# Performance work log

Hardware: AMD Instinct MI355X
Metric: run time of the kernel (lower is better)

Reference implementation:

```python
"""Hybrid bidirectional encoder trunk (1 layer) with parallel, gated token-mixer branches.

Layer:
  x = x + 1/2 * SwiGLU_1(RMSNorm(x))                      (macaron first half-step)
  h = RMSNorm(x)
  [q | k | v | f | g_a | g_b] = h @ W_in                   (single combined input projection)
  y_a = WindowGQA(q, k, v; per-head sink, shared T5 bias) @ W_a   (branch A -> D_MODEL)
  y_b = Re(FFT2_{pos, group-ch}(f)) @ W_b                  (branch B -> D_MODEL)
  x = x + (sigmoid(g_a) * y_a + sigmoid(g_b) * y_b) @ W_out
  x = x + 1/2 * SwiGLU_2(RMSNorm(x))                      (macaron second half-step)
out = RMSNorm_final(x)

Inputs: x (BATCH, SEQ, D_MODEL) float32 plus parameters (layer-stacked with leading DEPTH axis,
except the relative-position bias table which is shared by all layers).
Output: (BATCH, SEQ, D_MODEL).
"""
import jax, jax.numpy as jnp
from jax import lax
import numpy as np

D_MODEL = 1024
BATCH = 8
SEQ = 2048
DEPTH = 1

N_HEADS = 8
N_KV = 2
GQ = N_HEADS // N_KV
HD = 64
Q_WIDTH = N_HEADS * HD
KV_WIDTH = N_KV * HD
WINDOW = 128
BLK = 128
N_FGROUPS = 4
FG_DIM = 128
F_WIDTH = N_FGROUPS * FG_DIM
N_BUCKETS = 32
MAX_DIST = 128
D_FF = 2816
EPS = 1e-6
NEG = -1e30
IN_WIDTH = Q_WIDTH + 2 * KV_WIDTH + F_WIDTH + 2 * D_MODEL


def _rms(x, g):
    xf = x.astype(jnp.float32)
    y = xf * lax.rsqrt(jnp.mean(xf * xf, axis=-1, keepdims=True) + EPS)
    return (y * g.astype(jnp.float32)).astype(x.dtype)


def _swiglu(h, w_up, w_down):
    gate, up = jnp.split(h @ w_up, 2, axis=-1)
    return (jax.nn.silu(gate) * up) @ w_down


def _t5_bucket_and_rel():
    """Static relative offsets (key - query) inside a 3-block key window and their T5 buckets."""
    rel = (np.arange(3 * BLK)[None, :] - BLK) - np.arange(BLK)[:, None]
    half = N_BUCKETS // 2
    max_exact = half // 2
    ret = (rel > 0).astype(np.int32) * half
    n = np.abs(rel)
    n_safe = np.maximum(n, 1).astype(np.float32)
    large = max_exact + (np.log(n_safe / max_exact) / np.log(MAX_DIST / max_exact)
                         * (half - max_exact)).astype(np.int32)
    large = np.minimum(large, half - 1)
    bucket = ret + np.where(n < max_exact, n, large)
    return rel, bucket.astype(np.int32)


def _window_attention(q, k, v, sink, rel_bias):
    B, S = q.shape[0], q.shape[1]
    nb = S // BLK
    qb = q.reshape(B, nb, BLK, N_KV, GQ, HD).astype(jnp.float32)
    pad = ((0, 0), (BLK, BLK), (0, 0))
    kp = jnp.pad(k, pad).reshape(B, nb + 2, BLK, N_KV, HD)
    vp = jnp.pad(v, pad).reshape(B, nb + 2, BLK, N_KV, HD)

    def win(t):
        return jnp.concatenate([t[:, :-2], t[:, 1:-1], t[:, 2:]], axis=2).astype(jnp.float32)

    kw, vw = win(kp), win(vp)
    s = jnp.einsum('bnqkgd,bnjkd->bnkgqj', qb, kw) * (HD ** -0.5)

    rel, bucket = _t5_bucket_and_rel()
    bias = rel_bias.astype(jnp.float32)[bucket]
    bias = jnp.transpose(bias, (2, 0, 1)).reshape(N_KV, GQ, BLK, 3 * BLK)
    key_idx = np.arange(nb)[:, None] * BLK - BLK + np.arange(3 * BLK)[None, :]
    mask = (np.abs(rel) <= WINDOW)[None] & ((key_idx >= 0) & (key_idx < S))[:, None, :]
    mask = jnp.asarray(mask)[None, :, None, None]
    s = jnp.where(mask, s + bias, NEG)

    sk = sink.astype(jnp.float32).reshape(1, 1, N_KV, GQ, 1, 1)
    m = jnp.maximum(s.max(axis=-1, keepdims=True), sk)
    p = jnp.exp(s - m)
    w = p / (p.sum(axis=-1, keepdims=True) + jnp.exp(sk - m))
    o = jnp.einsum('bnkgqj,bnjkd->bnqkgd', w, vw)
    return o.reshape(B, S, Q_WIDTH).astype(q.dtype)


def _fourier_mix(f):
    B, S = f.shape[0], f.shape[1]
    fg = f.astype(jnp.float32).reshape(B, S, N_FGROUPS, FG_DIM)
    y = jnp.fft.fft2(fg, axes=(1, 3), norm="ortho").real
    return y.reshape(B, S, F_WIDTH).astype(f.dtype)


def setup_inputs(seed: int = 0) -> dict:
    key = jax.random.key(seed)
    ks = jax.random.split(key, 20)
    f32 = jnp.float32

    def w(k, shape, fan_in):
        return jax.random.normal(k, shape, f32) * (fan_in ** -0.5)

    def gain(k, shape):
        return 1.0 + 0.02 * jax.random.normal(k, shape, f32)

    return {
        "x": jax.random.normal(ks[0], (BATCH, SEQ, D_MODEL), f32),
        "g_ffn1": gain(ks[1], (DEPTH, D_MODEL)),
        "w_up1": w(ks[2], (DEPTH, D_MODEL, 2 * D_FF), D_MODEL),
        "w_down1": w(ks[3], (DEPTH, D_FF, D_MODEL), D_FF),
        "g_mix": gain(ks[4], (DEPTH, D_MODEL)),
        "w_in": w(ks[5], (DEPTH, D_MODEL, IN_WIDTH), D_MODEL),
        "b_gate": 0.01 * jax.random.normal(ks[6], (DEPTH, 2 * D_MODEL), f32),
        "sink": 0.5 * jax.random.normal(ks[7], (DEPTH, N_HEADS), f32),
        "rel_bias": 0.5 * jax.random.normal(ks[8], (N_BUCKETS, N_HEADS), f32),
        "w_branch_a": w(ks[9], (DEPTH, Q_WIDTH, D_MODEL), Q_WIDTH),
        "w_branch_b": w(ks[10], (DEPTH, F_WIDTH, D_MODEL), F_WIDTH),
        "w_out": w(ks[11], (DEPTH, D_MODEL, D_MODEL), D_MODEL),
        "g_ffn2": gain(ks[12], (DEPTH, D_MODEL)),
        "w_up2": w(ks[13], (DEPTH, D_MODEL, 2 * D_FF), D_MODEL),
        "w_down2": w(ks[14], (DEPTH, D_FF, D_MODEL), D_FF),
        "g_final": gain(ks[15], (D_MODEL,)),
    }


def reference(x, g_ffn1, w_up1, w_down1, g_mix, w_in, b_gate, sink, rel_bias,
              w_branch_a, w_branch_b, w_out, g_ffn2, w_up2, w_down2, g_final):
    o_q = Q_WIDTH
    o_k = o_q + KV_WIDTH
    o_v = o_k + KV_WIDTH
    o_f = o_v + F_WIDTH
    for l in range(DEPTH):
        x = x + 0.5 * _swiglu(_rms(x, g_ffn1[l]), w_up1[l], w_down1[l])
        h = _rms(x, g_mix[l])
        z = h @ w_in[l]
        q, k, v = z[..., :o_q], z[..., o_q:o_k], z[..., o_k:o_v]
        f = z[..., o_v:o_f]
        gates = jax.nn.sigmoid(z[..., o_f:] + b_gate[l])
        gate_a, gate_b = gates[..., :D_MODEL], gates[..., D_MODEL:]
        y_a = _window_attention(q, k, v, sink[l], rel_bias) @ w_branch_a[l]
        y_b = _fourier_mix(f) @ w_branch_b[l]
        x = x + (gate_a * y_a + gate_b * y_b) @ w_out[l]
        x = x + 0.5 * _swiglu(_rms(x, g_ffn2[l]), w_up2[l], w_down2[l])
    return _rms(x, g_final)
```

## Files before the change

### kernel.hip

```cpp
#include <hip/hip_runtime.h>
#include <cstdio>
#include <cstdint>
#include <cmath>

#define LAS __attribute__((address_space(3)))
#define GAS __attribute__((address_space(1)))
typedef unsigned short bf16_t;
typedef short bf16x8 __attribute__((ext_vector_type(8)));
typedef float f32x4 __attribute__((ext_vector_type(4)));
typedef float f32x16 __attribute__((ext_vector_type(16)));
typedef unsigned u32x4 __attribute__((ext_vector_type(4)));
typedef float f32x2_t __attribute__((ext_vector_type(2)));
typedef __bf16 bf16x2_t __attribute__((ext_vector_type(2)));
typedef short s16x4 __attribute__((ext_vector_type(4)));

constexpr int DM = 1024, NB = 8, SEQ = 2048, MTOK = NB * SEQ, DFF = 2816, NUP = 2 * DFF, INW = 3328;
constexpr int KAB = 1536;
constexpr float LOG2E = 1.4426950408889634f;
constexpr float QSCALE = 0.125f * LOG2E;
constexpr float RMS_EPS = 1e-6f;

__device__ __forceinline__ unsigned cvtpk(float lo, float hi) { f32x2_t v = {lo, hi}; bf16x2_t b = __builtin_convertvector(v, bf16x2_t); return __builtin_bit_cast(unsigned, b); }
__device__ __forceinline__ u32x4 pack8(f32x4 a, f32x4 b) { u32x4 w; w.x = cvtpk(a[0], a[1]); w.y = cvtpk(a[2], a[3]); w.z = cvtpk(b[0], b[1]); w.w = cvtpk(b[2], b[3]); return w; }
#ifndef WT_STORES
// ... 183 lines not shown
                    f32x4 x0 = *(const f32x4*)(xin + off), x1 = *(const f32x4*)(xin + off + 4);
                    x0 = x0 + acc[ai][bj][m][0] * alpha; x1 = x1 + acc[ai][bj][m][1] * alpha;
                    st16f(xout + off, x0); st16f(xout + off + 4, x1);
                    ss += (x0[0] * x0[0] + x0[1] * x0[1]) + (x0[2] * x0[2] + x0[3] * x0[3]) + (x1[0] * x1[0] + x1[1] * x1[1]) + (x1[2] * x1[2] + x1[3] * x1[3]);
                    if (XB) st16(XB + off, pack8(x0, x1));
                }
                ss += __shfl_xor(ss, 16); ss += __shfl_xor(ss, 32);
                if (fq == 0) P[rl * 4 + wc] = ss;
            }
        asm volatile("s_waitcnt lgkmcnt(0)" ::: "memory"); __builtin_amdgcn_s_barrier(); asm volatile("" ::: "memory");
        const int tid = wid * 64 + lane;
        if (tid < 256) { const f32x4 p = *(const LAS f32x4*)(P + tid * 4); RSo[(size_t)(u.pm * 256 + tid) * 4 + u.pn] = (p[0] + p[1]) + (p[2] + p[3]); }
    }
};
struct EpiWin {
    static constexpr bool AFTER_DRAIN = false; static constexpr int MID_T = -1;
    const float* RS; const float* bg; bf16_t* QKV; bf16_t* FT; bf16_t* GATES;
    __device__ __forceinline__ void mid(Acc&, const Unit&, int, int, int, int) const {}
    __device__ __forceinline__ void operator()(const Acc& acc, const Unit& u, int wr, int wc, int fr, int fq) const {
        asm volatile("" : "+v"(fr), "+v"(fq));
        if (u.pn < 3) {
            const int row0 = u.pm * 256 + wr * 64 + fr, col0 = u.pn * 256 + wc * 32 + 8 * fq;
#pragma unroll
            for (int ai = 0; ai < 2; ++ai)
#pragma unroll
                for (int m = 0; m < 4; ++m) { const int row = row0 + ai * 128 + m * 16; const float r = row_rinv(RS, row);
#pragma unroll
                    for (int bj = 0; bj < 2; ++bj) st16(QKV + (size_t)row * 768 + col0 + bj * 128, pack8(acc[ai][bj][m][0] * r, acc[ai][bj][m][1] * r)); }
        } else if (u.pn < 5) {
            f32x4 rt[2][2];
#pragma unroll
            for (int bj = 0; bj < 2; ++bj)
#pragma unroll
                for (int n = 0; n < 2; ++n)
#pragma unroll
                    for (int j = 0; j < 4; ++j) rt[bj][n][j] = row_rinv(RS, u.pm * 256 + bj * 128 + wc * 32 + 8 * fq + 4 * n + j);
            const int b = u.pm >> 3, s0 = (u.pm & 7) * 256 + wc * 32 + 8 * fq;
#pragma unroll
            for (int ai = 0; ai < 2; ++ai)
#pragma unroll
                for (int m = 0; m < 4; ++m) { const int ch = (u.pn - 3) * 256 + ai * 128 + wr * 64 + m * 16 + fr; bf16_t* base = FT + ((size_t)(b * 512 + ch)) * SEQ + s0;
#pragma unroll
                    for (int bj = 0; bj < 2; ++bj) st16(base + bj * 128, pack8(acc[ai][bj][m][0] * rt[bj][0], acc[ai][bj][m][1] * rt[bj][1])); }
        } else {
            const int c0 = (u.pn - 5) * 128 + wc * 32 + 8 * fq, row0 = u.pm * 256 + wr * 64 + fr;
            f32x4 ba[2], bb[2];
#pragma unroll
            for (int n = 0; n < 2; ++n) { ba[n] = *(const f32x4*)(bg + c0 + 4 * n); bb[n] = *(const f32x4*)(bg + DM + c0 + 4 * n); }
#pragma unroll
            for (int ai = 0; ai < 2; ++ai)
#pragma unroll
                for (int m = 0; m < 4; ++m) { const int row = row0 + ai * 128 + m * 16; const float r = row_rinv(RS, row);
                    f32x4 ra[2], gb[2];
#pragma unroll
                    for (int n = 0; n < 2; ++n) { const f32x4 za = acc[ai][0][m][n] * r + ba[n], zb = acc[ai][1][m][n] * r + bb[n];
#pragma unroll
                        for (int j = 0; j < 4; ++j) { const float ea = __builtin_amdgcn_exp2f(-za[j] * LOG2E), eb = __builtin_amdgcn_exp2f(-zb[j] * LOG2E);
                            ra[n][j] = (1.0f + eb) * __builtin_amdgcn_rcpf(1.0f + ea); gb[n][j] = __builtin_amdgcn_rcpf(1.0f + eb); } }
                    st16(GATES + (size_t)row * 2048 + c0, pack8(ra[0], ra[1])); st16(GATES + (size_t)row * 2048 + DM + c0, pack8(gb[0], gb[1])); }
        }
    }
};
struct EpiDft {
    static constexpr bool AFTER_DRAIN = false; static constexpr int MID_T = -1;
    bf16_t* AOPQ; int b;
    __device__ __forceinline__ void mid(Acc&, const Unit&, int, int, int, int) const {}
    __device__ __forceinline__ void operator()(const Acc& acc, const Unit& u, int wr, int wc, int fr, int fq) const {
        asm volatile("" : "+v"(fr), "+v"(fq));
        const int part = u.pm >> 3, k0 = (u.pm & 7) * 256 + wr * 64 + fr;
#pragma unroll
        for (int ai = 0; ai < 2; ++ai)
#pragma unroll
            for (int m = 0; m < 4; ++m) { const int k = k0 + ai * 128 + m * 16; bf16_t* base = AOPQ + ((size_t)(b * SEQ + k)) * KAB + 512 + part * 128 + wc * 32 + 8 * fq;
#pragma unroll
                for (int bj = 0; bj < 2; ++bj) st16(base + (u.pn * 2 + bj) * 256, pack8(acc[ai][bj][m][0], acc[ai][bj][m][1])); }
    }
};
struct EpiGate {
    static constexpr bool AFTER_DRAIN = false; static constexpr int MID_T = 8;
    const bf16_t* GATES; bf16_t* MX;
    __device__ __forceinline__ void scale(Acc& acc, const Unit& u, int wr, int wc, int fr, int fq, int goff) const {
        asm volatile("" : "+v"(fr), "+v"(fq));
#pragma unroll
        for (int ai = 0; ai < 2; ++ai)
#pragma unroll
            for (int m = 0; m < 4; ++m) { const int row = u.pm * 256 + ai * 128 + wr * 64 + m * 16 + fr;
#pragma unroll
                for (int bj = 0; bj < 2; ++bj) { const u32x4 w = *(const u32x4*)(GATES + (size_t)row * 2048 + goff + u.pn * 256 + bj * 128 + wc * 32 + 8 * fq);
                    f32x4 s0, s1; s0[0] = __builtin_bit_cast(float, w.x << 16); s0[1] = __builtin_bit_cast(float, w.x & 0xffff0000u); s0[2] = __builtin_bit_cast(float, w.y << 16); s0[3] = __builtin_bit_cast(float, w.y & 0xffff0000u);
                    s1[0] = __builtin_bit_cast(float, w.z << 16); s1[1] = __builtin_bit_cast(float, w.z & 0xffff0000u); s1[2] = __builtin_bit_cast(float, w.w << 16); s1[3] = __builtin_bit_cast(float, w.w & 0xffff0000u);
                    acc[ai][bj][m][0] = acc[ai][bj][m][0] * s0; acc[ai][bj][m][1] = acc[ai][bj][m][1] * s1; }
                asm volatile("" : "+v"(acc[ai][0][m][0]), "+v"(acc[ai][0][m][1]), "+v"(acc[ai][1][m][0]), "+v"(acc[ai][1][m][1]));
                if (m & 1) asm volatile("" ::: "memory"); }
    }
    __device__ __forceinline__ void mid(Acc& acc, const Unit& u, int wr, int wc, int fr, int fq) const { scale(acc, u, wr, wc, fr, fq, 0); }
    __device__ __forceinline__ void operator()(Acc& acc, const Unit& u, int wr, int wc, int fr, int fq) const {
        scale(acc, u, wr, wc, fr, fq, DM);
#pragma unroll
        for (int ai = 0; ai < 2; ++ai)
#pragma unroll
            for (int m = 0; m < 4; ++m) { const int row = u.pm * 256 + ai * 128 + wr * 64 + m * 16 + fr;
#pragma unroll
                for (int bj = 0; bj < 2; ++bj) st16(MX + (size_t)row * DM + u.pn * 256 + bj * 128 + wc * 32 + 8 * fq, pack8(acc[ai][bj][m][0], acc[ai][bj][m][1])); }
    }
};

namespace att {
constexpr int LDS_K = 0, LDS_V = 49152, LDS_OST = 98304;
__device__ __forceinline__ int crow(int r, int hi) { return (r & 3) + 8 * (r >> 2) + 4 * hi; }
__device__ __forceinline__ int t5_bucket(int rel) {
    const int n = rel < 0 ? -rel : rel; int b;
    if (n < 8) b = n; else if (n < 12) b = 8; else if (n < 16) b = 9; else if (n < 23) b = 10; else if (n < 32) b = 11; else if (n < 46) b = 12; else if (n < 64) b = 13; else if (n < 91) b = 14; else b = 15;
    return b + (rel > 0 ? 16 : 0);
}
__device__ __forceinline__ s16x4 vtr(const LAS unsigned char* p) { typedef short v4i16_t __attribute__((ext_vector_type(4))); return __builtin_bit_cast(s16x4, __builtin_amdgcn_ds_read_tr16_b64_v4i16((LAS v4i16_t*)p)); }
__device__ __forceinline__ unsigned short f2bf(float f) { unsigned u = __builtin_bit_cast(unsigned, f); return (unsigned short)((u + 0x7fffu + ((u >> 16) & 1u)) >> 16); }

__device__ __forceinline__ void attn_unit(LAS unsigned char* ring, LAS float* biasT  , LAS float* wsfAll  , const bf16_t* QKV, bf16_t* AOPQ,
                                          const float* sink, const float* relb, int b, int kvh, int n) {
    const int tid = threadIdx.x, lane = tid & 63, r32 = lane & 31, hi = lane >> 5, wid = __builtin_amdgcn_readfirstlane(tid >> 6);
    for (int t = tid; t < 4 * 257; t += 512) { const int g = t / 257, idx = t - g * 257; biasT[g * 260 + idx] = relb[t5_bucket(idx - 128) * 8 + kvh * 4 + g] * LOG2E; }
    const int tlo = (n == 0) ? 2 : 0, thi = (n == 15) ? 3 : 5;
    const size_t rowb = (size_t)b * SEQ; const int key0 = 128 * (n - 1);
    for (int t = tlo; t <= thi; ++t) {
        const bf16_t* ks = QKV + (rowb + key0 + 64 * t + lane) * 768 + 512 + kvh * 64 + wid * 8;
        __builtin_amdgcn_global_load_lds((const unsigned*)ks, (LAS unsigned*)(ring + LDS_K + t * 8192 + wid * 1024), 16, 0, 0);
        const bf16_t* vs = QKV + (rowb + key0 + 64 * t + 16 * (wid & 3) + (lane >> 2)) * 768 + 640 + kvh * 64 + (wid >> 2) * 32 + (lane & 3) * 8;
        __builtin_amdgcn_global_load_lds((const unsigned*)vs, (LAS unsigned*)(ring + LDS_V + t * 8192 + wid * 1024), 16, 0, 0);
    }
    asm volatile("s_waitcnt vmcnt(0) lgkmcnt(0)" ::: "memory"); __builtin_amdgcn_s_barrier(); asm volatile("" ::: "memory");
    const int g = wid >> 1, h = kvh * 4 + g;
    LAS float* wsf = wsfAll + wid * 64; const LAS float* bT = biasT + g * 260;
    const float sinkl = sink[h] * LOG2E;
    for (int qq = 0; qq < 2; ++qq) {
        const int q0 = (wid & 1) * 64 + 32 * qq, qpos = 128 + q0 + r32;
        const bf16_t* qp = QKV + (rowb + 128 * n + q0 + r32) * 768 + h * 64 + hi * 8;
        bf16x8 qr[4];
#pragma unroll
        for (int d0 = 0; d0 < 4; ++d0) qr[d0] = *(const bf16x8*)(qp + d0 * 16);
        float m_run = sinkl, l_run = hi ? 0.f : 1.f;
        f32x16 o0, o1;
#pragma unroll
        for (int r = 0; r < 16; ++r) { o0[r] = 0.f; o1[r] = 0.f; }
        int t0 = q0 >> 6, t1 = (287 + q0) >> 6; t0 = t0 < tlo ? tlo : t0; t1 = t1 > thi ? thi : t1;
        for (int t = t0; t <= t1; ++t) {
            f32x16 p0, p1;
#pragma unroll
            for (int r = 0; r < 16; ++r) { p0[r] = 0.f; p1[r] = 0.f; }
            const LAS unsigned char* kb = ring + LDS_K + t * 8192 + hi * 1024 + r32 * 16;
#pragma unroll
            for (int d0 = 0; d0 < 4; ++d0) { const bf16x8 k0 = *(const LAS bf16x8*)(kb + d0 * 2048), k1 = *(const LAS bf16x8*)(kb + d0 * 2048 + 512);
                p0 = __builtin_amdgcn_mfma_f32_32x32x16_bf16(k0, qr[d0], p0, 0, 0, 0); p1 = __builtin_amdgcn_mfma_f32_32x32x16_bf16(k1, qr[d0], p1, 0, 0, 0); }
            const int base = 64 * t - qpos + 128;
            float tm = -INFINITY;
#pragma unroll
            for (int r = 0; r < 16; ++r) { const int i0 = base + crow(r, hi), i1 = i0 + 32;
                const int c0 = i0 < 0 ? 0 : (i0 > 256 ? 256 : i0), c1 = i1 < 0 ? 0 : (i1 > 256 ? 256 : i1);
                const float b0 = bT[c0], b1 = bT[c1];
                p0[r] = (i0 >= 0 && i0 <= 256) ? p0[r] + b0 : -INFINITY; p1[r] = (i1 >= 0 && i1 <= 256) ? p1[r] + b1 : -INFINITY;
                tm = fmaxf(tm, fmaxf(p0[r], p1[r])); }
            tm = fmaxf(tm, __shfl_xor(tm, 32));
            const float mn = fmaxf(m_run, tm), alpha = __builtin_amdgcn_exp2f(m_run - mn); m_run = mn;
            float rs = 0.f;
#pragma unroll
            for (int r = 0; r < 16; ++r) { p0[r] = __builtin_amdgcn_exp2f(p0[r] - mn); p1[r] = __builtin_amdgcn_exp2f(p1[r] - mn); rs += p0[r] + p1[r]; }
            l_run = l_run * alpha + rs;
            if (hi == 0) wsf[r32] = alpha;
            asm volatile("s_waitcnt lgkmcnt(0)" ::: "memory");
#pragma unroll
            for (int r = 0; r < 16; ++r) { const float a = wsf[crow(r, hi)]; o0[r] *= a; o1[r] *= a; }
            u32x4 pw[4];
            pw[0] = (u32x4){cvtpk(p0[0], p0[1]), cvtpk(p0[2], p0[3]), cvtpk(p0[4], p0[5]), cvtpk(p0[6], p0[7])};
            pw[1] = (u32x4){cvtpk(p0[8], p0[9]), cvtpk(p0[10], p0[11]), cvtpk(p0[12], p0[13]), cvtpk(p0[14], p0[15])};
            pw[2] = (u32x4){cvtpk(p1[0], p1[1]), cvtpk(p1[2], p1[3]), cvtpk(p1[4], p1[5]), cvtpk(p1[6], p1[7])};
            pw[3] = (u32x4){cvtpk(p1[8], p1[9]), cvtpk(p1[10], p1[11]), cvtpk(p1[12], p1[13]), cvtpk(p1[14], p1[15])};
            const LAS unsigned char* vb = ring + LDS_V + t * 8192 + ((lane >> 4) & 1) * 32 + (lane & 3) * 8 + (4 * hi + ((lane & 15) >> 2)) * 64;
#pragma unroll
            for (int ks = 0; ks < 4; ++ks) {
                const s16x4 l0 = vtr(vb + ks * 1024), h0 = vtr(vb + ks * 1024 + 512), l1 = vtr(vb + 4096 + ks * 1024), h1 = vtr(vb + 4096 + ks * 1024 + 512);
                const bf16x8 v0 = (bf16x8){l0[0], l0[1], l0[2], l0[3], h0[0], h0[1], h0[2], h0[3]}, v1 = (bf16x8){l1[0], l1[1], l1[2], l1[3], h1[0], h1[1], h1[2], h1[3]};
                const bf16x8 pa = __builtin_bit_cast(bf16x8, pw[ks]);
                o0 = __builtin_amdgcn_mfma_f32_32x32x16_bf16(pa, v0, o0, 0, 0, 0); o1 = __builtin_amdgcn_mfma_f32_32x32x16_bf16(pa, v1, o1, 0, 0, 0);
            }
        }
        const float lt = l_run + __shfl_xor(l_run, 32);
        if (hi == 0) wsf[32 + r32] = lt;
        asm volatile("s_waitcnt lgkmcnt(0)" ::: "memory");
        LAS unsigned short* stg = (LAS unsigned short*)(ring + LDS_OST + wid * 4096);
#pragma unroll
        for (int r = 0; r < 16; ++r) { const int orow = crow(r, hi); const float rli = __builtin_amdgcn_rcpf(wsf[32 + orow]);
            stg[orow * 64 + r32] = f2bf(o0[r] * rli); stg[orow * 64 + 32 + r32] = f2bf(o1[r] * rli); }
        asm volatile("s_waitcnt lgkmcnt(0)" ::: "memory");
#pragma unroll
        for (int i = 0; i < 4; ++i) { const int row = i * 8 + (lane >> 3), ch = lane & 7; const u32x4 v = *(const LAS u32x4*)(stg + row * 64 + ch * 8);
            st16(AOPQ + (rowb + 128 * n + q0 + row) * KAB + h * 64 + ch * 8, v); }
        asm volatile("s_waitcnt lgkmcnt(0)" ::: "memory");
    }
}
}

constexpr size_t MiB = 1u << 20;
constexpr size_t WS_CTL = 0, CTL_ZERO_BYTES = 64 * 1024;
constexpr size_t WS_RS = 256 * 1024;
constexpr size_t RS_BYTES = (size_t)MTOK * 4 * 4;
constexpr size_t WS_WUP1 = 2 * MiB;
constexpr size_t WS_WDN1 = WS_WUP1 + 11 * MiB;
constexpr size_t WS_WIN = WS_WDN1 + 11 * MiB / 2;
constexpr size_t WS_WAB = WS_WIN + 13 * MiB / 2;
constexpr size_t WS_WO = WS_WAB + 3 * MiB;
constexpr size_t WS_WUP2 = WS_WO + 2 * MiB;
constexpr size_t WS_WDN2 = WS_WUP2 + 11 * MiB;
constexpr size_t WS_TM = WS_WDN2 + 11 * MiB / 2;
constexpr size_t WS_XB = WS_TM + 16 * MiB;
constexpr size_t WS_ACT = WS_XB + 32 * MiB;
constexpr size_t WS_AFF = WS_ACT;
constexpr size_t WS_QKV = WS_ACT;
constexpr size_t WS_FT = WS_QKV + 24 * MiB;
constexpr size_t WS_MX = WS_ACT;
constexpr size_t WS_GATES = WS_FT + 16 * MiB;
constexpr size_t WS_AOPQ = WS_GATES + 64 * MiB;
constexpr size_t WS_X2 = WS_ACT + 88 * MiB;
constexpr size_t WS_END = WS_AOPQ + 48 * MiB;
static_assert(WS_END <= 256 * MiB && WS_AFF + 88 * MiB <= WS_END && WS_MX + 32 * MiB <= WS_GATES && WS_RS + 4 * RS_BYTES <= WS_WUP1, "d_ws map");
static_assert(WS_X2 + 64 * MiB <= WS_END && WS_X2 >= WS_MX + 32 * MiB, "X2 placement");

constexpr int RING_BYTES = 131072, LDSCTL_OFF = RING_BYTES, MISC_OFF = LDSCTL_OFF + 320, BIAS_OFF = LDSCTL_OFF + 512, WSF_OFF = BIAS_OFF + 4 * 260 * 4, LDS_BYTES = 147456;
static_assert(WSF_OFF + 8 * 64 * 4 <= LDS_BYTES, "LDS map");

#define XB_TMO      128
#define XB_XCNT(j)  (256  + 64 * (j))
#define XB_XSUB(j)  (1280 + 64 * (j))
#define XB_XGEN(j)  (2304 + 64 * (j))
#define XB_TOP      3328
#define XB_TOPGEN   3392
#define XCD_BAR_WORDS 3456
#define XB_SPIN_CAP (1u << 18)
__device__ __forceinline__ unsigned xb_ld(unsigned* p)              { return __hip_atomic_load(p, __ATOMIC_RELAXED, __HIP_MEMORY_SCOPE_AGENT); }
__device__ __forceinline__ unsigned xb_add(unsigned* p, unsigned v) { return __hip_atomic_fetch_add(p, v, __ATOMIC_RELAXED, __HIP_MEMORY_SCOPE_AGENT); }
__device__ __forceinline__ unsigned xb_xcc_id() { return (unsigned)__builtin_amdgcn_s_getreg((3 << 11) | 20) & 0xFu; }
#define XB_SPIN(cond, bar) do { unsigned _sp = 0; while (cond) { __builtin_amdgcn_s_sleep(1); \
    if ((++_sp & 255u) == 0u) { if (xb_ld(&(bar)[XB_TMO])) break; if (_sp > XB_SPIN_CAP) { atomicAdd(&(bar)[XB_TMO], 1u); break; } } } } while (0)
struct XcdBarrier { unsigned* bar; unsigned x; volatile LAS unsigned* st; };
__device__ __forceinline__ XcdBarrier xcd_barrier_post(unsigned* bar, volatile LAS unsigned* st) {
    XcdBarrier b; b.bar = bar; b.x = xb_xcc_id(); b.st = st;
    if (threadIdx.x == 0) (void)xb_add(&bar[XB_XCNT(b.x)], 1u);
    return b;
}
__device__ __forceinline__ void xcd_barrier_complete(unsigned* bar, unsigned x, unsigned& nloc, unsigned& nx) {
    const unsigned G = gridDim.x * gridDim.y * gridDim.z;
    unsigned sum, cnt, mine, sp = 0u;
    for (;;) {
        sum = 0u; cnt = 0u; mine = 0u;
#pragma unroll
        for (unsigned j = 0; j < 16; ++j) { const unsigned c = xb_ld(&bar[XB_XCNT(j)]); sum += c; cnt += (c > 0u) ? 1u : 0u; mine = (j == x) ? c : mine; }
        if (sum == G) break;
        __builtin_amdgcn_s_sleep(1);
        if ((++sp & 255u) == 0u) { if (xb_ld(&bar[XB_TMO])) break; if (sp > XB_SPIN_CAP) { atomicAdd(&bar[XB_TMO], 1u); break; } }
    }
    nloc = mine > 0u ? mine : 1u; nx = cnt > 0u ? cnt : 1u;
}
__device__ __forceinline__ void xcd_barrier(const XcdBarrier& b) {
    asm volatile("s_waitcnt vmcnt(0)" ::: "memory");
    __syncthreads();
    if (threadIdx.x == 0) {
        unsigned* bar = b.bar;
        __builtin_amdgcn_s_waitcnt(0);
        unsigned nloc = b.st[0], nx = b.st[1];
        if (nloc == 0u) { xcd_barrier_complete(bar, b.x, nloc, nx); b.st[0] = nloc; b.st[1] = nx; }
        const unsigned old = xb_add(&bar[XB_XSUB(b.x)], 1u);
        const unsigned gen = old / nloc;
        if (old + 1u == (gen + 1u) * nloc) {
            __builtin_amdgcn_fence(__ATOMIC_RELEASE, "agent");
            asm volatile("s_waitcnt vmcnt(0)" ::: "memory");
            const unsigned og = xb_add(&bar[XB_TOP], 1u);
            const unsigned tg = og / nx;
            if (og + 1u == (tg + 1u) * nx) xb_add(&bar[XB_TOPGEN], 1u);
            else XB_SPIN(xb_ld(&bar[XB_TOPGEN]) == tg, bar);
            __builtin_amdgcn_fence(__ATOMIC_ACQUIRE, "agent");
            xb_add(&bar[XB_XGEN(b.x)], 1u);
            asm volatile("s_waitcnt vmcnt(0)" ::: "memory");
        } else {
            XB_SPIN(xb_ld(&bar[XB_XGEN(b.x)]) == gen, bar);
            __builtin_amdgcn_fence(__ATOMIC_ACQUIRE, "agent");
            asm volatile("s_waitcnt vmcnt(0)" ::: "memory");
        }
    }
    __syncthreads();
}


__device__ __forceinline__ void group_barrier(unsigned* cnt, unsigned target, bool pure, unsigned* tmo) {
    asm volatile("s_waitcnt vmcnt(0)" ::: "memory");
    __syncthreads();
    if (threadIdx.x == 0) {
        if (!pure) { __builtin_amdgcn_fence(__ATOMIC_RELEASE, "agent"); asm volatile("s_waitcnt vmcnt(0)" ::: "memory"); }
        (void)xb_add(cnt, 1u);
        unsigned sp = 0u;
        while (xb_ld(cnt) < target) { __builtin_amdgcn_s_sleep(1); if ((++sp & 255u) == 0u) { if (xb_ld(tmo)) break; if (sp > XB_SPIN_CAP) { atomicAdd(tmo, 1u); break; } } }
        __builtin_amdgcn_fence(__ATOMIC_ACQUIRE, "agent");
        asm volatile("s_waitcnt vmcnt(0)" ::: "memory");
    }
    __syncthreads();
}

__device__ __forceinline__ float wave_sum(float v) {
#pragma unroll
    for (int o = 1; o < 64; o <<= 1) v += __shfl_xor(v, o);
    return v;
}
__device__ __forceinline__ void transpose_item(const float* W, int ldsrc, int srccol0, int k0, const float* gk, float cs, bf16_t* WT, int ldd, int drow0, LAS float* scr, int lane) {
#pragma unroll 8
    for (int i = 0; i < 32; ++i) { const int kk = 2 * i + (lane >> 5); float v = W[(size_t)(k0 + kk) * ldsrc + srccol0 + (lane & 31)]; if (gk) v *= gk[k0 + kk]; scr[kk * 33 + (lane & 31)] = v * cs; }
    asm volatile("s_waitcnt lgkmcnt(0)" ::: "memory");
    const int c = lane & 7;
#pragma unroll
    for (int j = 0; j < 4; ++j) { const int n = (lane >> 3) + 8 * j; const LAS float* s = scr + (8 * c) * 33 + n;
        u32x4 o; o.x = cvtpk(s[0 * 33], s[1 * 33]); o.y = cvtpk(s[2 * 33], s[3 * 33]); o.z = cvtpk(s[4 * 33], s[5 * 33]); o.w = cvtpk(s[6 * 33], s[7 * 33]);
        *(u32x4*)(WT + (size_t)(drow0 + n) * ldd + k0 + 8 * c) = o; }
    asm volatile("s_waitcnt lgkmcnt(0)" ::: "memory");
}
__device__ __forceinline__ int map_up(int rho) { const int pn = rho >> 8, i = rho & 255; return i < 128 ? 128 * pn + i : DFF + 128 * pn + (i - 128); }
__device__ __forceinline__ int map_in(int rho) { if (rho < 1280) return rho; const int t = (rho - 1280) >> 8, i = (rho - 1280) & 255; return i < 128 ? 1280 + 128 * t + i : 2304 + 128 * t + (i - 128); }

struct Args { const float* in[16]; float* out; unsigned char* ws; };

__global__ void __launch_bounds__(512, 2) mega_fwd(Args args) {
    extern __shared__ __attribute__((aligned(16))) unsigned char lds_raw[];
    LAS unsigned char* lds = (LAS unsigned char*)lds_raw;
    volatile LAS unsigned* MISC = (volatile LAS unsigned*)(lds + MISC_OFF);
    const int tid = threadIdx.x, lane = tid & 63, wave = __builtin_amdgcn_readfirstlane(tid >> 6);
    const int G = gridDim.x, bx = blockIdx.x;
    const int vcu = (G % 8 == 0) ? (bx % 8) * (G / 8) + bx / 8 : bx;
    unsigned char* ws = args.ws;
    unsigned* ctl = (unsigned*)(ws + WS_CTL);
    const float* x = args.in[0]; const float* g_ffn1 = args.in[1]; const float* w_up1 = args.in[2]; const float* w_dn1 = args.in[3]; const float* g_mix = args.in[4]; const float* w_in = args.in[5];
    const float* b_gate = args.in[6]; const float* sink = args.in[7]; const float* rel_bias = args.in[8]; const float* w_a = args.in[9]; const float* w_b = args.in[10]; const float* w_o = args.in[11];
    const float* g_ffn2 = args.in[12]; const float* w_up2 = args.in[13]; const float* w_dn2 = args.in[14]; const float* g_final = args.in[15];
    float* out = args.out;
    bf16_t* Wup1 = (bf16_t*)(ws + WS_WUP1); bf16_t* Wdn1 = (bf16_t*)(ws + WS_WDN1); bf16_t* Win = (bf16_t*)(ws + WS_WIN); bf16_t* Wab = (bf16_t*)(ws + WS_WAB); bf16_t* Wo = (bf16_t*)(ws + WS_WO);
    bf16_t* Wup2 = (bf16_t*)(ws + WS_WUP2); bf16_t* Wdn2 = (bf16_t*)(ws + WS_WDN2); bf16_t* Tm = (bf16_t*)(ws + WS_TM); bf16_t* XB = (bf16_t*)(ws + WS_XB);
    bf16_t* AFF = (bf16_t*)(ws + WS_AFF); bf16_t* QKV = (bf16_t*)(ws + WS_QKV); bf16_t* FT = (bf16_t*)(ws + WS_FT); bf16_t* MX = (bf16_t*)(ws + WS_MX); bf16_t* GATES = (bf16_t*)(ws + WS_GATES); bf16_t* AOPQ = (bf16_t*)(ws + WS_AOPQ);
    float* RS0 = (float*)(ws + WS_RS); float* RS1 = (float*)(ws + WS_RS + RS_BYTES); float* RS2 = (float*)(ws + WS_RS + 2 * RS_BYTES); float* RS3 = (float*)(ws + WS_RS + 3 * RS_BYTES); float* X2 = (float*)(ws + WS_X2);

    for (int u = tid; u < (LDS_BYTES - LDSCTL_OFF) / 4; u += 512) ((LAS unsigned*)(lds + LDSCTL_OFF))[u] = 0u;
    __syncthreads();
    XcdBarrier bar = xcd_barrier_post(ctl + 1024, MISC + 8);
    unsigned* grp_cnt = ctl + 8192 + 64 * (bx & 7); unsigned* grp_census = ctl + 6144 + 16 * (bx & 7); unsigned grp_gen = 0u; bool grp_pure = false;
    if (tid == 0) (void)xb_add(grp_census + (bar.x & 15u), 1u);
#define GRID_BAR() xcd_barrier(bar)
#define GROUP_BAR() do { ++grp_gen; group_barrier(grp_cnt, grp_gen * (unsigned)(G / 8), grp_pure, ctl + 1024 + XB_TMO); } while (0)
#ifndef REPEAT
#define REPEAT -1
#endif
#ifndef NREP
#define NREP 2
#endif
#define PH(n) for (int rep_ = 0; rep_ < ((n) == REPEAT ? NREP : 1); ++rep_)

    PH(0) {
        const int gw = vcu * 8 + wave, NGW = G * 8;
        LAS float* cosT = (LAS float*)(lds + 8 * 8448);
        for (int j = tid; j < 2048; j += 512) cosT[j] = cospif((float)j * (1.0f / 1024.0f));
        __syncthreads();
        {
            LAS float* scr = (LAS float*)(lds + wave * 8448);
            constexpr int I_UP = 16 * (NUP / 32), I_DN = (DFF / 64) * (DM / 32), I_IN = 16 * (INW / 32), I_A = 8 * 32, I_O = 16 * 32;
            constexpr int NITEMS = 2 * I_UP + 2 * I_DN + I_IN + I_A + I_O;
            const int kr = lane >> 3, c4 = lane & 7;
            struct TI { const float* src; const float* gk; bf16_t* dst; int ldsrc, ldd, k0; float cs; };
            auto decode = [&](int it, TI& t) {
                int r = it;
                if (r < 2 * I_UP) { const int second = r >= I_UP; if (second) r -= I_UP; const int nb = r % (NUP / 32), kb = r / (NUP / 32);
                    t.src = (second ? w_up2 : w_up1) + map_up(32 * nb); t.ldsrc = NUP; t.gk = second ? g_ffn2 : g_ffn1; t.cs = 1.0f; t.dst = (second ? Wup2 : Wup1) + (size_t)(32 * nb) * DM; t.ldd = DM; t.k0 = 64 * kb; return; }
                r -= 2 * I_UP;
                if (r < 2 * I_DN) { const int second = r >= I_DN; if (second) r -= I_DN; const int nb = r % 32, kb = r / 32;
                    t.src = (second ? w_dn2 : w_dn1) + 32 * nb; t.ldsrc = DM; t.gk = nullptr; t.cs = 1.0f; t.dst = (second ? Wdn2 : Wdn1) + (size_t)(32 * nb) * DFF; t.ldd = DFF; t.k0 = 64 * kb; return; }
                r -= 2 * I_DN;
                if (r < I_IN) { const int nb = r % (INW / 32), kb = r / (INW / 32);
                    t.src = w_in + map_in(32 * nb); t.ldsrc = INW; t.gk = g_mix; t.cs = (32 * nb < 512) ? QSCALE : 1.0f; t.dst = Win + (size_t)(32 * nb) * DM; t.ldd = DM; t.k0 = 64 * kb; return; }
                r -= I_IN;
                if (r < I_A) { const int nb = r % 32, kb = r / 32; t.src = w_a + 32 * nb; t.ldsrc = DM; t.gk = nullptr; t.cs = 1.0f; t.dst = Wab + (size_t)(32 * nb) * KAB; t.ldd = KAB; t.k0 = 64 * kb; return; }
                r -= I_A;
                { const int nb = r % 32, kb = r / 32; t.src = w_o + 32 * nb; t.ldsrc = DM; t.gk = nullptr; t.cs = 1.0f; t.dst = Wo + (size_t)(32 * nb) * DM; t.ldd = DM; t.k0 = 64 * kb; }
            };
            f32x4 cur[8], nxt[8]; float gc[8], gn[8];
            TI tc, tn;
            int it = gw;
            if (it < NITEMS) { decode(it, tc);
#pragma unroll
                for (int i = 0; i < 8; ++i) { const int k = tc.k0 + 8 * i + kr; cur[i] = *(const f32x4*)(tc.src + (size_t)k * tc.ldsrc + 4 * c4); gc[i] = tc.gk ? tc.gk[k] : 1.0f; } }
            while (it < NITEMS) {
                const int itn = it + NGW; const bool hn = itn < NITEMS;
                if (hn) { decode(itn, tn);
#pragma unroll
                    for (int i = 0; i < 8; ++i) { const int k = tn.k0 + 8 * i + kr; nxt[i] = *(const f32x4*)(tn.src + (size_t)k * tn.ldsrc + 4 * c4); gn[i] = tn.gk ? tn.gk[k] : 1.0f; } }
#pragma unroll
                for (int i = 0; i < 8; ++i) { const float sc = gc[i] * tc.cs; LAS float* p = scr + (8 * i + kr) * 33 + 4 * c4; p[0] = cur[i][0] * sc; p[1] = cur[i][1] * sc; p[2] = cur[i][2] * sc; p[3] = cur[i][3] * sc; }
                asm volatile("s_waitcnt lgkmcnt(0)" ::: "memory");
                { const int c = lane & 7;
#pragma unroll
                  for (int j = 0; j < 4; ++j) { const int n = (lane >> 3) + 8 * j; const LAS float* s = scr + (8 * c) * 33 + n;
                      u32x4 o; o.x = cvtpk(s[0 * 33], s[1 * 33]); o.y = cvtpk(s[2 * 33], s[3 * 33]); o.z = cvtpk(s[4 * 33], s[5 * 33]); o.w = cvtpk(s[6 * 33], s[7 * 33]);
                      st16(tc.dst + (size_t)n * tc.ldd + tc.k0 + 8 * c, o); } }
                asm volatile("s_waitcnt lgkmcnt(0)" ::: "memory");
                if (hn) { tc = tn;
#pragma unroll
                    for (int i = 0; i < 8; ++i) { cur[i] = nxt[i]; gc[i] = gn[i]; } }
                it = itn;
            }
        }
        {
            f32x4 v[4], w[4]; int m = gw;
            if (m < MTOK) { const f32x4* xr = (const f32x4*)(x + (size_t)m * DM) + 2 * lane;
#pragma unroll
                for (int j = 0; j < 2; ++j) { v[2 * j] = xr[128 * j]; v[2 * j + 1] = xr[128 * j + 1]; } }
            while (m < MTOK) {
                const int mn = m + NGW;
                if (mn < MTOK) { const f32x4* xr = (const f32x4*)(x + (size_t)mn * DM) + 2 * lane;
#pragma unroll
                    for (int j = 0; j < 2; ++j) { w[2 * j] = xr[128 * j]; w[2 * j + 1] = xr[128 * j + 1]; } }
                float s = 0.f;
#pragma unroll
                for (int j = 0; j < 4; ++j) s += (v[j][0] * v[j][0] + v[j][1] * v[j][1]) + (v[j][2] * v[j][2] + v[j][3] * v[j][3]);
                s = wave_sum(s);
#pragma unroll
                for (int j = 0; j < 2; ++j) st16(XB + (size_t)m * DM + 512 * j + 8 * lane, pack8(v[2 * j], v[2 * j + 1]));
                if (lane == 0) *(f32x4*)(RS0 + (size_t)m * 4) = (f32x4){s, 0.f, 0.f, 0.f};
#pragma unroll
                for (int j = 0; j < 4; ++j) v[j] = w[j];
                m = mn;
            }
        }
        {
            LAS float* tab = (LAS float*)(lds + 8 * 8448 + 8192 + wave * 4096);
            for (int item = gw; item < 2048; item += NGW) {
                const int kg = item >> 4, ng = item & 15, g = kg >> 5, j0 = (8 * kg) & 255, part = j0 >> 7, c0 = j0 & 127, n = 64 * ng + lane;
#pragma unroll
                for (int i = 0; i < 16; ++i) { const int idx = lane + 64 * i, cp = idx >> 3, e = idx & 7, ph = ((c0 + e) * cp) & 127; tab[idx] = part ? -cosT[(16 * ph - 512) & 2047] : cosT[16 * ph]; }
                asm volatile("s_waitcnt lgkmcnt(0)" ::: "memory");
                float a8[8];
#pragma unroll
                for (int e = 0; e < 8; ++e) a8[e] = 0.f;
                const float* wp = w_b + (size_t)(g * 128) * DM + n;
#pragma unroll 8
                for (int cp = 0; cp < 128; ++cp) { const float w = wp[(size_t)cp * DM]; const f32x4 t0 = *(const LAS f32x4*)(tab + cp * 8), t1 = *(const LAS f32x4*)(tab + cp * 8 + 4);
                    a8[0] += w * t0[0]; a8[1] += w * t0[1]; a8[2] += w * t0[2]; a8[3] += w * t0[3]; a8[4] += w * t1[0]; a8[5] += w * t1[1]; a8[6] += w * t1[2]; a8[7] += w * t1[3]; }
                const float sc = 0.08838834764831845f;
                u32x4 o; o.x = cvtpk(a8[0] * sc, a8[1] * sc); o.y = cvtpk(a8[2] * sc, a8[3] * sc); o.z = cvtpk(a8[4] * sc, a8[5] * sc); o.w = cvtpk(a8[6] * sc, a8[7] * sc);
                st16(Wab + (size_t)n * KAB + 512 + 8 * kg, o);
                asm volatile("s_waitcnt lgkmcnt(0)" ::: "memory");
            }
        }
        for (int idx = vcu * 512 + tid; idx < 4096 * 256; idx += G * 512) {
            const int rT = idx >> 8, s0 = (idx & 255) * 8, part = rT >> 11, k = rT & 2047; const float sc = 0.022097086912079608f;
            float v[8];
#pragma unroll
            for (int e = 0; e < 8; ++e) { const int ph = (k * (s0 + e)) & 2047; v[e] = cosT[part ? ((ph - 512) & 2047) : ph] * sc; }
            u32x4 o; o.x = cvtpk(v[0], v[1]); o.y = cvtpk(v[2], v[3]); o.z = cvtpk(v[4], v[5]); o.w = cvtpk(v[6], v[7]);
            st16(Tm + (size_t)rT * SEQ + s0, o);
        }
        __syncthreads();
    }
    GRID_BAR();
    grp_pure = (G % 8 == 0) && (xb_ld(grp_census + (bar.x & 15u)) == (unsigned)(G / 8));

    PH(1) { SchedPlain S; S.T.init(MTOK, NUP, G, bx); S.A = (const char*)XB; S.Bt = (const char*)Wup1; S.tA = (size_t)256 * DM * 2; S.tB = (size_t)256 * DM * 2;
      EpiSwiGLU E{RS0, AFF}; pg8::gemm_phase<EpiSwiGLU, SchedPlain, true>(lds, pg8::GemmP{DM, DM, DM}, S, E); }
    GROUP_BAR();
    PH(2) { SchedPlain S; S.T.init(MTOK, DM, G, bx); S.A = (const char*)AFF; S.Bt = (const char*)Wdn1; S.tA = (size_t)256 * DFF * 2; S.tB = (size_t)256 * DFF * 2;
      EpiResid E{x, out, XB, RS1, 0.5f}; pg8::gemm_phase<EpiResid, SchedPlain, false>(lds, pg8::GemmP{DFF, DFF, DFF}, S, E); }
    GROUP_BAR();
    PH(3) { SchedWin S; S.T.init(MTOK, INW, G, bx); S.X = (const char*)XB; S.W = (const char*)Win; S.tX = (size_t)256 * DM * 2; S.tW = (size_t)256 * DM * 2;
      EpiWin E{RS1, b_gate, QKV, FT, GATES}; pg8::gemm_phase<EpiWin, SchedWin, true>(lds, pg8::GemmP{DM, DM, DM}, S, E); }
    GROUP_BAR();
    { const int b = bx & 7, j = bx >> 3;
      PH(41) { SchedOne S; S.u0 = Unit{j >> 1, j & 1}; S.A = (const char*)(Tm + (size_t)(j >> 1) * 256 * SEQ); S.Bt = (const char*)(FT + ((size_t)b * 512 + (size_t)(j & 1) * 256) * SEQ);
        EpiDft E{AOPQ, b}; pg8::gemm_phase<EpiDft, SchedOne, false>(lds, pg8::GemmP{SEQ, SEQ, SEQ}, S, E); }
      PH(42) { att::attn_unit(lds, (LAS float*)(lds + BIAS_OFF), (LAS float*)(lds + WSF_OFF), QKV, AOPQ, sink, rel_bias, b, j & 1, j >> 1);
        asm volatile("s_waitcnt lgkmcnt(0)" ::: "memory"); __builtin_amdgcn_s_barrier(); }
    }
    GROUP_BAR();
    PH(5) { SchedPlain S; S.T.init(MTOK, DM, G, bx); S.A = (const char*)AOPQ; S.Bt = (const char*)Wab; S.tA = (size_t)256 * KAB * 2; S.tB = (size_t)256 * KAB * 2;
      EpiGate E{GATES, MX}; pg8::gemm_phase<EpiGate, SchedPlain, false>(lds, pg8::GemmP{KAB, KAB, KAB}, S, E); }
    GROUP_BAR();
    PH(6) { SchedPlain S; S.T.init(MTOK, DM, G, bx); S.A = (const char*)MX; S.Bt = (const char*)Wo; S.tA = (size_t)256 * DM * 2; S.tB = (size_t)256 * DM * 2;
      EpiResid E{out, X2, XB, RS2, 1.0f}; pg8::gemm_phase<EpiResid, SchedPlain, false>(lds, pg8::GemmP{DM, DM, DM}, S, E); }
    GROUP_BAR();
    PH(7) { SchedPlain S; S.T.init(MTOK, NUP, G, bx); S.A = (const char*)XB; S.Bt = (const char*)Wup2; S.tA = (size_t)256 * DM * 2; S.tB = (size_t)256 * DM * 2;
      EpiSwiGLU E{RS2, AFF}; pg8::gemm_phase<EpiSwiGLU, SchedPlain, true>(lds, pg8::GemmP{DM, DM, DM}, S, E); }
    GROUP_BAR();
    PH(8) { SchedPlain S; S.T.init(MTOK, DM, G, bx); S.A = (const char*)AFF; S.Bt = (const char*)Wdn2; S.tA = (size_t)256 * DFF * 2; S.tB = (size_t)256 * DFF * 2;
      EpiResid E{X2, out, nullptr, RS3, 0.5f}; pg8::gemm_phase<EpiResid, SchedPlain, false>(lds, pg8::GemmP{DFF, DFF, DFF}, S, E); }
    GROUP_BAR();
    PH(9) { const int gw = (bx & 7) * SEQ + (bx >> 3) * 8 + wave, NGW = (G / 8) * 8, mend = ((bx & 7) + 1) * SEQ;
      f32x4 gv[4];
#pragma unroll
      for (int j = 0; j < 4; ++j) gv[j] = ((const f32x4*)g_final)[lane + 64 * j];
      for (int m = gw; m < mend; m += NGW) { const float r = row_rinv(RS3, m); f32x4* xr = (f32x4*)(out + (size_t)m * DM) + lane;
#pragma unroll
          for (int j = 0; j < 4; ++j) xr[64 * j] = xr[64 * j] * gv[j] * r; }
    }
}

extern "C" void kernel_launch(void* const* d_in, const int* in_sizes, int n_in, void* d_out, int out_size, void* d_ws, size_t ws_size, hipStream_t stream) {
    static int grid = 0;
    if (grid == 0) {
        if (n_in != 16 || in_sizes[0] != MTOK * DM || out_size != MTOK * DM || ws_size < WS_END) { fprintf(stderr, "kernel_launch: unexpected shapes (n_in %d, ws %zu)\n", n_in, ws_size); grid = -1; return; }
        int dev = 0, cus = 0, per_cu = 0;
        if (hipGetDevice(&dev) != hipSuccess || hipDeviceGetAttribute(&cus, hipDeviceAttributeMultiprocessorCount, dev) != hipSuccess) { grid = -1; return; }
        if (hipFuncSetAttribute((const void*)mega_fwd, hipFuncAttributeMaxDynamicSharedMemorySize, LDS_BYTES) != hipSuccess) { fprintf(stderr, "kernel_launch: hipFuncSetAttribute failed\n"); grid = -1; return; }
        if (hipOccupancyMaxActiveBlocksPerMultiprocessor(&per_cu, (const void*)mega_fwd, 512, LDS_BYTES) != hipSuccess || per_cu < 1) { fprintf(stderr, "kernel_launch: occupancy query says %d\n", per_cu); }
        (void)hipGetLastError();
        grid = cus;
        if (grid != 256) { fprintf(stderr, "kernel_launch: needs 256 CUs, device has %d\n", cus); grid = -1; return; }
    }
    if (grid < 0) return;
    if (hipMemsetAsync((char*)d_ws + WS_CTL, 0, CTL_ZERO_BYTES, stream) != hipSuccess) return;
    Args a{};
    for (int i = 0; i < 16; ++i) a.in[i] = (const float*)d_in[i];
    a.out = (float*)d_out; a.ws = (unsigned char*)d_ws;
    hipLaunchKernelGGL(mega_fwd, dim3(grid), dim3(512), LDS_BYTES, stream, a);
}
```

Measured before the change: 932.0 us.

## Fuse final RMSNorm into last down-projection GEMM epilogue with in-tile group barrier

Adds an epilogue for the second FFN down-projection that adds the residual, computes per-tile partial row sums of squares, publishes them, waits at a group barrier, and then applies the final RMSNorm to the accumulators held in registers before writing output. This removes a separate final phase that re-read and re-wrote the full output tensor after a grid barrier. The cost is that accumulators must stay live across a spin barrier inside the epilogue. It also depends on every tile of the group reaching the barrier; if one CTA owns several tiles of a group, this could deadlock or time out.

```diff
diff --git a/kernel.hip b/kernel.hip
--- a/kernel.hip
+++ b/kernel.hip
@@ -509,6 +509,53 @@
     }
     __syncthreads();
 }
+
+
+struct EpiFinal {
+    static constexpr bool AFTER_DRAIN = true; static constexpr int MID_T = -1;
+    const float* xin; float* out; float* RSo; const float* gfin; float alpha; unsigned* cnt; unsigned target; bool pure; unsigned* tmo;
+    __device__ __forceinline__ void mid(Acc&, const Unit&, int, int, int, int) const {}
+    __device__ __forceinline__ void operator()(const Acc&, const Unit&, int, int, int, int) const {}
+    __device__ __forceinline__ void fused(Acc& acc, const Unit& u, int wr, int wc, int fr, int fq, LAS unsigned char* lds, int wid, int lane) const {
+        asm volatile("" : "+v"(fr), "+v"(fq));
+        LAS float* P = (LAS float*)lds;
+#pragma unroll
+        for (int ai = 0; ai < 2; ++ai)
+#pragma unroll
+            for (int m = 0; m < 4; ++m) {
+                const int rl = ai * 128 + wr * 64 + m * 16 + fr, row = u.pm * 256 + rl; float ss = 0.f;
+#pragma unroll
+                for (int bj = 0; bj < 2; ++bj) {
+                    const size_t off = (size_t)row * DM + u.pn * 256 + bj * 128 + wc * 32 + 8 * fq;
+                    f32x4 x0 = *(const f32x4*)(xin + off), x1 = *(const f32x4*)(xin + off + 4);
+                    x0 = x0 + acc[ai][bj][m][0] * alpha; x1 = x1 + acc[ai][bj][m][1] * alpha;
+                    acc[ai][bj][m][0] = x0; acc[ai][bj][m][1] = x1;
+                    ss += (x0[0] * x0[0] + x0[1] * x0[1]) + (x0[2] * x0[2] + x0[3] * x0[3]) + (x1[0] * x1[0] + x1[1] * x1[1]) + (x1[2] * x1[2] + x1[3] * x1[3]);
+                }
+                ss += __shfl_xor(ss, 16); ss += __shfl_xor(ss, 32);
+                if (fq == 0) P[rl * 4 + wc] = ss;
+            }
+        asm volatile("s_waitcnt lgkmcnt(0)" ::: "memory"); __builtin_amdgcn_s_barrier(); asm volatile("" ::: "memory");
+        const int tid = wid * 64 + lane;
+        if (tid < 256) { const f32x4 p = *(const LAS f32x4*)(P + tid * 4); RSo[(size_t)(u.pm * 256 + tid) * 4 + u.pn] = (p[0] + p[1]) + (p[2] + p[3]); }
+        group_barrier(cnt, target, pure, tmo);
+        asm volatile("" : "+v"(fr), "+v"(fq));
+        f32x4 gv[2][2];
+#pragma unroll
+        for (int bj = 0; bj < 2; ++bj)
+#pragma unroll
+            for (int n = 0; n < 2; ++n) gv[bj][n] = *(const f32x4*)(gfin + u.pn * 256 + bj * 128 + wc * 32 + 8 * fq + 4 * n);
+#pragma unroll
+        for (int ai = 0; ai < 2; ++ai)
+#pragma unroll
+            for (int m = 0; m < 4; ++m) {
+                const int row = u.pm * 256 + ai * 128 + wr * 64 + m * 16 + fr; const float r = row_rinv(RSo, row);
+#pragma unroll
+                for (int bj = 0; bj < 2; ++bj) { const size_t off = (size_t)row * DM + u.pn * 256 + bj * 128 + wc * 32 + 8 * fq;
+                    st16f(out + off, acc[ai][bj][m][0] * gv[bj][0] * r); st16f(out + off + 4, acc[ai][bj][m][1] * gv[bj][1] * r); }
+            }
+    }
+};
 
 __device__ __forceinline__ float wave_sum(float v) {
 #pragma unroll
@@ -697,16 +744,8 @@
       EpiSwiGLU E{RS2, AFF}; pg8::gemm_phase<EpiSwiGLU, SchedPlain, true>(lds, pg8::GemmP{DM, DM, DM}, S, E); }
     GROUP_BAR();
     PH(8) { SchedPlain S; S.T.init(MTOK, DM, G, bx); S.A = (const char*)AFF; S.Bt = (const char*)Wdn2; S.tA = (size_t)256 * DFF * 2; S.tB = (size_t)256 * DFF * 2;
-      EpiResid E{X2, out, nullptr, RS3, 0.5f}; pg8::gemm_phase<EpiResid, SchedPlain, false>(lds, pg8::GemmP{DFF, DFF, DFF}, S, E); }
-    GROUP_BAR();
-    PH(9) { const int gw = (bx & 7) * SEQ + (bx >> 3) * 8 + wave, NGW = (G / 8) * 8, mend = ((bx & 7) + 1) * SEQ;
-      f32x4 gv[4];
-#pragma unroll
-      for (int j = 0; j < 4; ++j) gv[j] = ((const f32x4*)g_final)[lane + 64 * j];
-      for (int m = gw; m < mend; m += NGW) { const float r = row_rinv(RS3, m); f32x4* xr = (f32x4*)(out + (size_t)m * DM) + lane;
-#pragma unroll
-          for (int j = 0; j < 4; ++j) xr[64 * j] = xr[64 * j] * gv[j] * r; }
-    }
+      ++grp_gen; EpiFinal E{X2, out, RS3, g_final, 0.5f, grp_cnt, grp_gen * (unsigned)(G / 8), grp_pure, ctl + 1024 + XB_TMO};
+      pg8::gemm_phase<EpiFinal, SchedPlain, false>(lds, pg8::GemmP{DFF, DFF, DFF}, S, E); }
 }
 
 extern "C" void kernel_launch(void* const* d_in, const int* in_sizes, int n_in, void* d_out, int out_size, void* d_ws, size_t ws_size, hipStream_t stream) {
```

After: 909.5 us. 1.02x faster.
